# Kernel optimization log

Measured on AMD Instinct MI355X. Metric: run time of the kernel, lower is better.

Reference implementation:

```python
import math
import functools
import jax
import jax.numpy as jnp
from jax import lax
import numpy as np

D_MODEL = 1024
BATCH = 8
SEQ = 2048
DEPTH = 2
DEC_BATCH = 128
DEC_SEQ = 4
PAST_LEN = 2048
PAGE_SIZE = 128

N_META = 16
BLOCK = 128
D_FF = 2816
EPS = 1e-6
FOX_HEADS = 4
FOX_HD = 64
FOX_W = FOX_HEADS * FOX_HD
SSD_HEADS = 8
SSD_HD = 64
SSD_W = SSD_HEADS * SSD_HD
SSD_GROUPS = 2
SSD_STATE = 64
SSD_CONV = 4
SSD_CONV_DIM = SSD_W + 2 * SSD_GROUPS * SSD_STATE
GLA_HEADS = 4
GLA_DK = 32
GLA_DV = 64
GLA_KW = GLA_HEADS * GLA_DK
GLA_W = GLA_HEADS * GLA_DV
GLA_RANK = 16
GLA_TAU = 16.0
D_MIX = FOX_W + SSD_W + GLA_W
IN_SIZES = (FOX_W, FOX_W, FOX_W, FOX_HEADS, SSD_W, SSD_CONV_DIM, SSD_HEADS,
            GLA_KW, GLA_KW, GLA_W, GLA_RANK, GLA_W)
N_IN = sum(IN_SIZES)
IN_SPLITS = tuple(int(v) for v in np.cumsum(IN_SIZES)[:-1])


def rmsnorm(x, g):
    xf = x.astype(jnp.float32)
    y = xf * lax.rsqrt(jnp.mean(xf * xf, axis=-1, keepdims=True) + EPS)
    return (y * g.astype(jnp.float32)).astype(x.dtype)


def swiglu(x, w_in, w_out):
    g, u = jnp.split(x @ w_in, 2, axis=-1)
    return (jax.nn.silu(g) * u) @ w_out


def causal_conv(u, buf, w, bias):
    width = w.shape[0]
    full = jnp.concatenate([buf.astype(u.dtype), u], axis=1)
    out = lax.conv_general_dilated(full, w[:, None, :].astype(u.dtype), window_strides=(1,),
                                   padding='VALID', dimension_numbers=('NWC', 'WIO', 'NWC'),
                                   feature_group_count=u.shape[-1])
    return jax.nn.silu(out + bias), full[:, full.shape[1] - (width - 1):]


def fox_block(q, k, v, fq, fk, qpos, kpos):
    s = jnp.einsum('bqhd,bkhd->bhqk', q, k).astype(jnp.float32) * (FOX_HD ** -0.5)
    s = s + (jnp.transpose(fq, (0, 2, 1))[..., :, None] - jnp.transpose(fk, (0, 2, 1))[..., None, :])
    s = jnp.where(kpos[None, :] <= qpos[:, None], s, -jnp.inf)
    p = jax.nn.softmax(s, axis=-1).astype(v.dtype)
    return jnp.einsum('bhqk,bkhd->bqhd', p, v)


def fox_prompt(q, k, v, logf):
    b, t = q.shape[0], q.shape[1]
    F = jnp.cumsum(logf.astype(jnp.float32), axis=1)
    pos = jnp.arange(t)
    o_meta = fox_block(q[:, :N_META], k[:, :N_META], v[:, :N_META], F[:, :N_META], F[:, :N_META],
                       pos[:N_META], pos[:N_META])
    nb = (t - N_META) // BLOCK
    qb = jnp.swapaxes(q[:, N_META:].reshape(b, nb, BLOCK, FOX_HEADS, FOX_HD), 0, 1)
    fb = jnp.swapaxes(F[:, N_META:].reshape(b, nb, BLOCK, FOX_HEADS), 0, 1)
    pb = pos[N_META:].reshape(nb, BLOCK)
    o = lax.map(lambda a: fox_block(a[0], k, v, a[1], F, a[2], pos), (qb, fb, pb))
    o = jnp.swapaxes(o, 0, 1).reshape(b, nb * BLOCK, FOX_HEADS, FOX_HD)
    return jnp.concatenate([o_meta, o], axis=1)


def fox_sample(q, k, v, logf, k_past, v_past, logf_past):
    kk = jnp.concatenate([k_past.astype(k.dtype), k], axis=1)
    vv = jnp.concatenate([v_past.astype(v.dtype), v], axis=1)
    F = jnp.cumsum(jnp.concatenate([logf_past.astype(jnp.float32), logf.astype(jnp.float32)], axis=1), axis=1)
    p_len = k_past.shape[1]
    pos = jnp.arange(kk.shape[1])
    return fox_block(q, kk, vv, F[:, p_len:], F, pos[p_len:], pos)


def ssd_chunks(xdt, da, bh, ch, h, chunk):
    b, L = xdt.shape[0], xdt.shape[1]
    nc = L // chunk
    tri = jnp.tril(jnp.ones((chunk, chunk), dtype=bool))

    def blocks(a):
        return jnp.swapaxes(a.reshape((b, nc, chunk) + a.shape[2:]), 0, 1)

    def step(hc, inp):
        xc, dac, bc, cc = inp
        cs = jnp.cumsum(dac, axis=1)
        seg = jnp.where(tri[None, :, :, None], cs[:, :, None, :] - cs[:, None, :, :], -jnp.inf)
        w_ts = jnp.einsum('bthn,bshn->btsh', cc, bc) * jnp.exp(seg)
        y = jnp.einsum('btsh,bshp->bthp', w_ts, xc) + jnp.einsum('bthn,bhpn->bthp', cc, hc) * jnp.exp(cs)[..., None]
        end = cs[:, -1]
        hc = hc * jnp.exp(end)[:, :, None, None] + jnp.einsum('bshn,bsh,bshp->bhpn', bc, jnp.exp(end[:, None] - cs), xc)
        return hc, y

    h, ys = lax.scan(step, h, (blocks(xdt), blocks(da), blocks(bh), blocks(ch)))
    return jnp.swapaxes(ys, 0, 1).reshape(xdt.shape), h


def ssd_mix(x, dt, a, bm, cm, h0, segments):
    f32 = jnp.float32
    rep = SSD_HEADS // SSD_GROUPS
    xdt = x.astype(f32) * dt[..., None]
    da = dt * a
    bh = jnp.repeat(bm.astype(f32), rep, axis=2)
    ch = jnp.repeat(cm.astype(f32), rep, axis=2)
    h = h0.astype(f32)
    ys, start = [], 0
    for length, chunk in segments:
        sl = slice(start, start + length)
        y, h = ssd_chunks(xdt[:, sl], da[:, sl], bh[:, sl], ch[:, sl], h, chunk)
        ys.append(y)
        start += length
    return jnp.concatenate(ys, axis=1), h


def gla_chunks(q, k, v, g, s, chunk):
    b, L = q.shape[0], q.shape[1]
    nc = L // chunk
    tri = jnp.tril(jnp.ones((chunk, chunk), dtype=bool))

    def blocks(a):
        return jnp.swapaxes(a.reshape((b, nc, chunk) + a.shape[2:]), 0, 1)

    def step(sc, inp):
        qc, kc, vc, gc = inp
        bc = jnp.cumsum(gc, axis=1)
        diff = jnp.where(tri[None, :, :, None, None], bc[:, :, None] - bc[:, None, :], -jnp.inf)
        att = jnp.einsum('bthk,bshk,btshk->btsh', qc, kc, jnp.exp(diff))
        o = jnp.einsum('btsh,bshv->bthv', att, vc) + jnp.einsum('bthk,bhkv->bthv', qc * jnp.exp(bc), sc)
        last = bc[:, -1]
        sc = sc * jnp.exp(last)[..., None] + jnp.einsum('bshk,bshv->bhkv', kc * jnp.exp(last[:, None] - bc), vc)
        return sc, o

    s, os_ = lax.scan(step, s, (blocks(q), blocks(k), blocks(v), blocks(g)))
    return jnp.swapaxes(os_, 0, 1).reshape(v.shape), s


def gla_mix(q, k, v, g, s0, segments):
    f32 = jnp.float32
    q, k, v, g = q.astype(f32), k.astype(f32), v.astype(f32), g.astype(f32)
    s = s0.astype(f32)
    os_, start = [], 0
    for length, chunk in segments:
        sl = slice(start, start + length)
        o, s = gla_chunks(q[:, sl], k[:, sl], v[:, sl], g[:, sl], s, chunk)
        os_.append(o)
        start += length
    return jnp.concatenate(os_, axis=1), s


def trunk_layer(x, lp, conv_buf, h0, s0, segments, fox_fn):
    f32 = jnp.float32
    b, t = x.shape[0], x.shape[1]
    x = x + 0.5 * swiglu(rmsnorm(x, lp['ffn1_norm']), lp['ffn1_w_in'], lp['ffn1_w_out'])
    h = rmsnorm(x, lp['mix_norm'])
    fq, fk, fv, ff, sz, sxbc, sdt, gq, gk, gv, glr, gg = jnp.split(h @ lp['w_mix_in'], IN_SPLITS, axis=-1)
    fq = rmsnorm(fq.reshape(b, t, FOX_HEADS, FOX_HD), lp['fox_q_norm'])
    fk = rmsnorm(fk.reshape(b, t, FOX_HEADS, FOX_HD), lp['fox_k_norm'])
    fv = fv.reshape(b, t, FOX_HEADS, FOX_HD)
    logf = jax.nn.log_sigmoid((ff + lp['fox_f_bias']).astype(f32))
    fox_o = fox_fn(fq, fk, fv, logf).reshape(b, t, FOX_W)
    xbc, conv_new = causal_conv(sxbc, conv_buf, lp['ssd_conv_w'], lp['ssd_conv_b'])
    sx, sb, sc = jnp.split(xbc, (SSD_W, SSD_W + SSD_GROUPS * SSD_STATE), axis=-1)
    sx = sx.reshape(b, t, SSD_HEADS, SSD_HD)
    dt = jax.nn.softplus((sdt + lp['ssd_dt_bias']).astype(f32))
    a = -jnp.exp(lp['ssd_a_log'].astype(f32))
    y, h_new = ssd_mix(sx, dt, a, sb.reshape(b, t, SSD_GROUPS, SSD_STATE),
                       sc.reshape(b, t, SSD_GROUPS, SSD_STATE), h0, segments)
    y = (y + sx.astype(f32) * lp['ssd_d'].astype(f32)[:, None]).astype(x.dtype)
    y = y.reshape(b, t, SSD_W) * jax.nn.silu(sz)
    ssd_o = rmsnorm(y.reshape(b, t, SSD_GROUPS, SSD_W // SSD_GROUPS),
                    lp['ssd_norm'].reshape(SSD_GROUPS, SSD_W // SSD_GROUPS)).reshape(b, t, SSD_W)
    glog = jax.nn.log_sigmoid((glr @ lp['gla_w_gate'] + lp['gla_gate_bias']).astype(f32)) / GLA_TAU
    go, s_new = gla_mix(gq.reshape(b, t, GLA_HEADS, GLA_DK) * (GLA_DK ** -0.5),
                        gk.reshape(b, t, GLA_HEADS, GLA_DK), gv.reshape(b, t, GLA_HEADS, GLA_DV),
                        glog.reshape(b, t, GLA_HEADS, GLA_DK), s0, segments)
    gla_o = rmsnorm(go.astype(x.dtype), lp['gla_norm']).reshape(b, t, GLA_W) * jax.nn.silu(gg)
    x = x + jnp.concatenate([fox_o, ssd_o, gla_o], axis=-1) @ lp['w_mix_out']
    x = x + 0.5 * swiglu(rmsnorm(x, lp['ffn2_norm']), lp['ffn2_w_in'], lp['ffn2_w_out'])
    return x, (fk, fv, logf, conv_new, h_new, s_new)


def setup_inputs(seed: int = 0) -> dict:
    key = jax.random.key(seed)
    keys = iter(jax.random.split(key, 48))
    f32 = jnp.float32

    def nrm(shape, scale=1.0):
        return jax.random.normal(next(keys), shape, f32) * scale

    def gain(shape):
        return 1.0 + nrm(shape, 0.02)

    n_pages = PAST_LEN // PAGE_SIZE
    n_used = DEC_BATCH * n_pages
    n_pool = n_used + n_used // 4
    page_table = jax.random.permutation(next(keys), n_pool)[:n_used].reshape(DEC_BATCH, n_pages).astype(jnp.int32)
    dt0 = jnp.exp(jax.random.uniform(next(keys), (DEPTH, SSD_HEADS), f32, math.log(1e-3), math.log(1e-1)))
    ssd_dt_bias = dt0 + jnp.log(-jnp.expm1(-dt0))
    return {
        'x_prompt': nrm((BATCH, SEQ, D_MODEL)),
        'x_sample': nrm((DEC_BATCH, DEC_SEQ, D_MODEL)),
        'cache_fox_k': nrm((DEPTH, n_pool, PAGE_SIZE, FOX_HEADS, FOX_HD)),
        'cache_fox_v': nrm((DEPTH, n_pool, PAGE_SIZE, FOX_HEADS, FOX_HD)),
        'cache_fox_logf': jax.nn.log_sigmoid(nrm((DEPTH, n_pool, PAGE_SIZE, FOX_HEADS)) + 3.0),
        'state_ssm': nrm((DEPTH, DEC_BATCH, SSD_HEADS, SSD_HD, SSD_STATE), 0.1),
        'state_conv': nrm((DEPTH, DEC_BATCH, SSD_CONV - 1, SSD_CONV_DIM)),
        'state_gla': nrm((DEPTH, DEC_BATCH, GLA_HEADS, GLA_DK, GLA_DV), 0.3),
        'page_table': page_table,
        'meta_tokens': nrm((N_META, D_MODEL)),
        'ffn1_norm': gain((DEPTH, D_MODEL)),
        'ffn1_w_in': nrm((DEPTH, D_MODEL, 2 * D_FF), D_MODEL ** -0.5),
        'ffn1_w_out': nrm((DEPTH, D_FF, D_MODEL), D_FF ** -0.5),
# ... rest of the reference not shown
```

## Files before the change

kernel.hip:

```cpp
#include <hip/hip_runtime.h>
#include <cstdio>
#include <cstdint>

constexpr int D_MODEL = 1024, BATCH = 8, SEQ = 2048, DEPTH = 2, DEC_BATCH = 128, DEC_SEQ = 4, PAST = 2048, PAGE = 128, NPAGES = 16, NPOOL = 2560;
constexpr int N_META = 16, TP = N_META + SEQ;
constexpr int D_FF = 2816;
constexpr float EPS = 1e-6f;
constexpr int N_IN = 2844, LDMI = 2848;
constexpr int C_FQ = 0, C_FK = 256, C_FV = 512, C_FF = 768, C_SZ = 772, C_XBC = 1284, C_DT = 2052, C_GQ = 2060, C_GK = 2188, C_GV = 2316, C_LR = 2572, C_GG = 2588;
constexpr int N_MAIN = 2816, CM_SZ = 768, CM_XBC = 1280, CM_GQ = 2048, CM_GK = 2176, CM_GV = 2304, CM_GG = 2560;
__host__ __device__ constexpr int main2ref(int c) { return c < 768 ? c : (c < 2048 ? c + 4 : (c < 2560 ? c + 12 : c + 28)); }
__host__ __device__ constexpr int small2ref(int j) { return j < 4 ? C_FF + j : (j < 12 ? C_DT + (j - 4) : (j < 28 ? C_LR + (j - 12) : -1)); }
constexpr int MP = BATCH * SEQ, MS = DEC_BATCH * DEC_SEQ, R_S = MP, R_META = MP + MS, M_REAL = R_META + N_META, M_PAD = 17152;
constexpr size_t O_YP = 0;
constexpr size_t O_YS = O_YP + (size_t)BATCH * SEQ * D_MODEL;
constexpr size_t O_KP = O_YS + (size_t)MS * D_MODEL;
constexpr size_t O_VP = O_KP + (size_t)DEPTH * BATCH * TP * 256;
constexpr size_t O_LFP = O_VP + (size_t)DEPTH * BATCH * TP * 256;
constexpr size_t O_SSMP = O_LFP + (size_t)DEPTH * BATCH * TP * 4;
constexpr size_t O_CONVP = O_SSMP + (size_t)DEPTH * BATCH * 8 * 64 * 64;
constexpr size_t O_GLAP = O_CONVP + (size_t)DEPTH * BATCH * 3 * 768;
constexpr size_t O_KS = O_GLAP + (size_t)DEPTH * BATCH * 4 * 32 * 64;
constexpr size_t O_VS = O_KS + (size_t)DEPTH * MS * 256;
constexpr size_t O_LFS = O_VS + (size_t)DEPTH * MS * 256;
// ... 1163 lines not shown
    for (int u = blockIdx.x; u < 11 * 16; u += gridDim.x) {
        const int rt = u >> 4, ct = u & 15, row0 = MP + 48 * rt, col0 = 64 * ct;
        const int ra = row0 + (tid >> 4), col = col0 + (tid & 15) * 4; const bool hasb = (tid >> 4) < 16;
        GAS f4* xpa = (GAS f4*)(X + (size_t)ra * 1024 + col); GAS f4* xpb = (GAS f4*)(X + (size_t)(ra + 32) * 1024 + col);
        f4 xa = *xpa, xb = *xpb;
        const GAS bf16* ap0 = (const GAS bf16*)A + (size_t)(row0 + r32) * K + wave * KW + 8 * hi; const GAS bf16* ap1 = ap0 + (size_t)32 * K;
        const GAS bf16* bp0 = (const GAS bf16*)Bt + (size_t)(col0 + r32) * K + wave * KW + 8 * hi; const GAS bf16* bp1 = bp0 + (size_t)32 * K;
        f32x16 c00, c01, c10, c11;
#pragma unroll
        for (int i = 0; i < 16; ++i) { c00[i] = 0.f; c01[i] = 0.f; c10[i] = 0.f; c11[i] = 0.f; }
        constexpr int QB = 4, NQ = (NS + QB - 1) / QB;
        bf16x8 fa0[2][QB], fa1[2][QB], fb0[2][QB], fb1[2][QB];
#define EGR_LOAD(buf, bat) do { \
            _Pragma("unroll") for (int j = 0; j < QB; ++j) if ((bat) * QB + j < NS) fa0[buf][j] = *(const GAS bf16x8*)(ap0 + ((bat) * QB + j) * 16); \
            _Pragma("unroll") for (int j = 0; j < QB; ++j) if ((bat) * QB + j < NS) fb0[buf][j] = *(const GAS bf16x8*)(bp0 + ((bat) * QB + j) * 16); \
            _Pragma("unroll") for (int j = 0; j < QB; ++j) if ((bat) * QB + j < NS) fa1[buf][j] = *(const GAS bf16x8*)(ap1 + ((bat) * QB + j) * 16); \
            _Pragma("unroll") for (int j = 0; j < QB; ++j) if ((bat) * QB + j < NS) fb1[buf][j] = *(const GAS bf16x8*)(bp1 + ((bat) * QB + j) * 16); } while (0)
#define EGR_MMA(buf, bat) do { _Pragma("unroll") for (int j = 0; j < QB; ++j) if ((bat) * QB + j < NS) { \
            c00 = __builtin_amdgcn_mfma_f32_32x32x16_bf16(fa0[buf][j], fb0[buf][j], c00, 0, 0, 0); c01 = __builtin_amdgcn_mfma_f32_32x32x16_bf16(fa0[buf][j], fb1[buf][j], c01, 0, 0, 0); \
            c10 = __builtin_amdgcn_mfma_f32_32x32x16_bf16(fa1[buf][j], fb0[buf][j], c10, 0, 0, 0); c11 = __builtin_amdgcn_mfma_f32_32x32x16_bf16(fa1[buf][j], fb1[buf][j], c11, 0, 0, 0); } } while (0)
        EGR_LOAD(0, 0);
#pragma unroll
        for (int bat = 0; bat < NQ; ++bat) {
            if (bat + 1 < NQ) { if ((bat + 1) & 1) EGR_LOAD(1, bat + 1); else EGR_LOAD(0, bat + 1); }
            if (bat & 1) EGR_MMA(1, bat); else EGR_MMA(0, bat);
        }
#undef EGR_LOAD
#undef EGR_MMA
        LAS float* red = (LAS float*)lds + wave * 4096;
#pragma unroll
        for (int i = 0; i < 16; ++i) { red[crow(i, hi) * 64 + r32] = c00[i]; red[crow(i, hi) * 64 + 32 + r32] = c01[i]; red[(32 + crow(i, hi)) * 64 + r32] = c10[i]; red[(32 + crow(i, hi)) * 64 + 32 + r32] = c11[i]; }
        __syncthreads();
        const LAS float* rp = (const LAS float*)lds + (tid >> 4) * 64 + (tid & 15) * 4;
        f4 sa = *(const LAS f4*)rp, sb = *(const LAS f4*)(rp + 32 * 64);
#pragma unroll
        for (int w = 1; w < 8; ++w) { sa += *(const LAS f4*)(rp + w * 4096); sb += *(const LAS f4*)(rp + w * 4096 + 32 * 64); }
        __syncthreads();
#pragma unroll
        for (int hb = 0; hb < 2; ++hb) {
            if (hb == 1 && !hasb) break;
            const int row = hb ? ra + 32 : ra; f4 x = hb ? xb : xa; const f4 acc = hb ? sb : sa;
            x[0] += acc[0] * scale; x[1] += acc[1] * scale; x[2] += acc[2] * scale; x[3] += acc[3] * scale;
            *(hb ? xpb : xpa) = x;
            *(GAS la::u2v*)(XB + (size_t)row * 1024 + col) = (la::u2v){fa::cvtpk(x[0], x[1]), fa::cvtpk(x[2], x[3])};
            const float ss = fa::row16_sum((x[0] * x[0] + x[1] * x[1]) + (x[2] * x[2] + x[3] * x[3]));
            if ((tid & 15) == 0) SSQP[(size_t)row * 16 + ct] = ss;
            if (final_ && row < R_META) *(GAS f4*)(out + O_YS + (size_t)(row - R_S) * 1024 + col) = x;
        }
    }
}
}

namespace sm {
using fa::bf16x8; using fa::f32x16; using fa::crow;
__device__ __forceinline__ void smalls_gemm(const bf16* XB, const bf16* Wt, const float* SSQP, float* MI, float* LF, const float* fbias, float* out, int l, LAS unsigned char* lds, int tid, int u0, int ustep, int uend) {
    const int lane = tid & 63, wave = __builtin_amdgcn_readfirstlane(tid >> 6), r32 = lane & 31, hi = lane >> 5;
    constexpr int NU = (M_REAL + 31) / 32;
    const GAS bf16* bp = (const GAS bf16*)Wt + (size_t)r32 * 1024 + wave * 128 + 8 * hi;
    const GAS bf16* ap = (const GAS bf16*)XB + (size_t)r32 * 1024 + wave * 128 + 8 * hi;
    bf16x8 fa_[8], fb_[8];
    if (u0 < uend) {
#pragma unroll
        for (int j = 0; j < 8; ++j) fa_[j] = *(const GAS bf16x8*)(ap + (size_t)u0 * 32 * 1024 + 16 * j);
#pragma unroll
        for (int j = 0; j < 8; ++j) fb_[j] = *(const GAS bf16x8*)(bp + 16 * j); }
    for (int u = u0; u < uend; u += ustep) {
        const int row0 = 32 * u;
        f32x16 c;
#pragma unroll
        for (int i = 0; i < 16; ++i) c[i] = 0.f;
#pragma unroll
        for (int j = 0; j < 8; ++j) c = __builtin_amdgcn_mfma_f32_32x32x16_bf16(fa_[j], fb_[j], c, 0, 0, 0);
        if (u + ustep < uend) {
#pragma unroll
            for (int j = 0; j < 8; ++j) fa_[j] = *(const GAS bf16x8*)(ap + (size_t)(u + ustep) * 32 * 1024 + 16 * j); }
        const float rs = pg8::rstd_of(SSQP, row0 + (tid >> 4));
        LAS float* red = (LAS float*)lds + wave * 1024;
#pragma unroll
        for (int i = 0; i < 16; ++i) red[crow(i, hi) * 32 + r32] = c[i];
        __syncthreads();
        const int rr = tid >> 4, c0 = (tid & 15) * 2; const int row = row0 + rr;
        float v0 = 0.f, v1 = 0.f;
#pragma unroll
        for (int w = 0; w < 8; ++w) { v0 += ((const LAS float*)lds)[w * 1024 + rr * 32 + c0]; v1 += ((const LAS float*)lds)[w * 1024 + rr * 32 + c0 + 1]; }
        __syncthreads();
        v0 *= rs; v1 *= rs;
        if (c0 < 28) { MI[(size_t)row * LDMI + small2ref(c0)] = v0; MI[(size_t)row * LDMI + small2ref(c0 + 1)] = v1; }
        if (c0 < 4 && row < M_REAL) {
            const float x0 = v0 + fbias[c0], x1 = v1 + fbias[c0 + 1];
            const float l0 = fminf(x0, 0.f) - log1pf(__expf(-fabsf(x0))), l1 = fminf(x1, 0.f) - log1pf(__expf(-fabsf(x1)));
            LF[(size_t)row * 4 + c0] = l0; LF[(size_t)row * 4 + c0 + 1] = l1;
            if (row < MP) { float* o = out + O_LFP + ((size_t)(l * BATCH + (row >> 11)) * TP + 16 + (row & 2047)) * 4 + c0; o[0] = l0; o[1] = l1; }
            else if (row < R_META) { float* o = out + O_LFS + ((size_t)l * MS + (row - R_S)) * 4 + c0; o[0] = l0; o[1] = l1; }
            else for (int cc = 0; cc < BATCH; ++cc) { float* o = out + O_LFP + ((size_t)(l * BATCH + cc) * TP + (row - R_META)) * 4 + c0; o[0] = l0; o[1] = l1; }
        }
    }
}
}

struct Args { const float* in[31]; float* out; unsigned char* ws; int ph_lo, ph_hi; };

__device__ __forceinline__ void transpose_item(const float* W, int ldw, int K, const float* g, bf16* WT, int mapkind, int nblk, int item, LAS float* scr, int lane) {
    const int kb = item / nblk, nb = item % nblk, k0 = 64 * kb, n0 = 32 * nb;
    const int kr = lane >> 3, n4 = (lane & 7) * 4;
    const int nd = n0 + n4;
    int src;
    if (mapkind == 1) { const int pn = nd >> 8, s = nd & 255; src = s < 128 ? 128 * pn + s : 2816 + 128 * pn + (s - 128); }
    else if (mapkind == 2) { const int pn = nd >> 8, sl = nd & 255; src = pn < 3 ? 256 * pn + 64 * ((sl >> 5) & 3) + 32 * (sl >> 7) + (sl & 31) : main2ref(nd); if (src >= ldw) src = -1; }
    else if (mapkind == 3) src = small2ref(nd);
    else src = nd < ldw ? nd : -1;
    typedef float f4t __attribute__((ext_vector_type(4)));
    f4t wv[8];
#pragma unroll
    for (int i = 0; i < 8; ++i) wv[i] = __builtin_nontemporal_load((const f4t*)(W + (size_t)(k0 + kr + 8 * i) * ldw + (src >= 0 ? src : 0)));
#pragma unroll
    for (int i = 0; i < 8; ++i) { const int kk = kr + 8 * i; const float gv = g ? g[k0 + kk] : 1.f;
#pragma unroll
        for (int e = 0; e < 4; ++e) scr[kk * 33 + n4 + e] = src >= 0 ? wv[i][e] * gv : 0.f; }
    LDS_WAIT();
    const int c = lane & 7;
#pragma unroll
    for (int j = 0; j < 4; ++j) { const int n = (lane >> 3) + 8 * j; const LAS float* s = scr + (8 * c) * 33 + n;
        v4u o; o.x = pk2(s[0 * 33], s[1 * 33]); o.y = pk2(s[2 * 33], s[3 * 33]); o.z = pk2(s[4 * 33], s[5 * 33]); o.w = pk2(s[6 * 33], s[7 * 33]);
        *(v4u*)(WT + (size_t)(n0 + n) * K + k0 + 8 * c) = o; }
    LDS_WAIT();
}

template <class T> __device__ __forceinline__ T* as_global(T* p) { return (T*)(__attribute__((address_space(1))) T*)p; }
__device__ __forceinline__ int tid_now(int wave_s) { int t; asm volatile("v_mbcnt_lo_u32_b32 %0, -1, 0\n\tv_mbcnt_hi_u32_b32 %0, -1, %0" : "=v"(t)); return t | (wave_s << 6); }
__global__ void __launch_bounds__(NWAVES * 64, 2) fwd(Args args) {
    extern __shared__ __attribute__((aligned(16))) unsigned char lds[];
    volatile LAS unsigned* MISC = (volatile LAS unsigned*)((LAS unsigned char*)lds + MISC_OFF);
    if (threadIdx.x < 32) MISC[threadIdx.x] = 0u;
    __syncthreads();
    XcdBarrier bar = xcd_barrier_post((unsigned*)(args.ws + WS_CTL) + CW_BAR, MISC + 8);
    volatile LAS unsigned long long* PT = (volatile LAS unsigned long long*)((LAS unsigned char*)lds + MISC_OFF + 256);
    if (threadIdx.x < 31) PT[threadIdx.x] = (unsigned long long)args.in[threadIdx.x];
    __syncthreads();
#define INP(i) ((const float*)(const GAS float*)PT[i])
    const int lo = args.ph_lo, hi = args.ph_hi;
    const int wave_s = __builtin_amdgcn_readfirstlane((int)threadIdx.x >> 6);
    int ph = 0;
#define BUF(name, off) float* name = (float*)(ws_ + (off))
#define BUFH(name, off) bf16* name = (bf16*)(ws_ + (off))
#define PHASE_BEGIN_R(R) if (lo <= ph && ph < hi) for (int rep_ = 0; rep_ < (R); ++rep_) { GAS unsigned char* wsg_ = (GAS unsigned char*)args.ws; GAS float* outg_ = (GAS float*)args.out; int tid = tid_now(wave_s); asm volatile("" : "+s"(wsg_), "+s"(outg_)); unsigned char* ws_ = (unsigned char*)wsg_;         \
        const int lane = tid & 63, wave = tid >> 6; const int gw = blockIdx.x * NWAVES + wave, NGW = gridDim.x * NWAVES; float* smem = (float*)lds; float* out = (float*)outg_; (void)lane; (void)wave; (void)gw; (void)NGW; (void)smem; (void)out; \
        BUF(X, WS_X); BUFH(XB, WS_XB); BUF(SSQP, WS_SSQ); BUFH(HB, WS_HB); BUFH(MIXB, WS_MIXB); BUF(MI, WS_MI); BUF(QN, WS_QN); BUF(KN, WS_KN); BUF(LF, WS_LF); BUF(FC, WS_FC); BUF(FCS, WS_FCS); \
        BUF(XBC, WS_XBC); BUF(DTB, WS_DT); BUF(GLOG, WS_GLOG); BUF(YS, WS_YS); BUF(GO, WS_GO); BUFH(QF, WS_QF); BUFH(KF, WS_KF); BUFH(VT, WS_VT); BUF(SSQH, WS_SSQH); BUFH(XC, WS_XC); BUFH(MIB, WS_MIB); (void)MIB; (void)QF; (void)KF; (void)VT; (void)SSQH; (void)XC; \
        (void)X; (void)XB; (void)SSQP; (void)HB; (void)MIXB; (void)MI; (void)QN; (void)KN; (void)LF; (void)FC; (void)FCS; (void)XBC; (void)DTB; (void)GLOG; (void)YS; (void)GO;
#define PHASE_END_R(R) if (ph + 1 < hi || rep_ + 1 < (R)) xcd_barrier(bar, tid_now(wave_s)); } ++ph;
#define PHASE_BEGIN PHASE_BEGIN_R(1)
#define PHASE_END PHASE_END_R(1)
#define WT_(l, off) ((bf16*)(ws_ + WS_WT + (size_t)(l) * WL_SIZE + (off)))

#define CONVERT_ITEM(it_, scr_, ln_) do { constexpr int I1 = 16 * 176, I2 = 44 * 32, I3 = 16 * 88, I4 = 16 * 32, I7 = 16, IL = 2 * I1 + 2 * I2 + I3 + I4 + I7; static_assert(IL == 10384, "item space"); \
        const int lw = (it_) / IL; int r = (it_) % IL; \
        if (r < I1) { transpose_item(INP(11) + (size_t)lw * 1024 * 5632, 5632, 1024, INP(10) + lw * 1024, WT_(lw, WL_W1), 1, 176, r, scr_, ln_); break; } r -= I1; \
        if (r < I2) { transpose_item(INP(12) + (size_t)lw * 2816 * 1024, 1024, 2816, nullptr, WT_(lw, WL_W2), 0, 32, r, scr_, ln_); break; } r -= I2; \
        if (r < I3) { transpose_item(INP(14) + (size_t)lw * 1024 * N_IN, N_IN, 1024, INP(13) + lw * 1024, WT_(lw, WL_W3), 2, 88, r, scr_, ln_); break; } r -= I3; \
        if (r < I4) { transpose_item(INP(27) + (size_t)lw * 1024 * 1024, 1024, 1024, nullptr, WT_(lw, WL_W4), 0, 32, r, scr_, ln_); break; } r -= I4; \
        if (r < I1) { transpose_item(INP(29) + (size_t)lw * 1024 * 5632, 5632, 1024, INP(28) + lw * 1024, WT_(lw, WL_W5), 1, 176, r, scr_, ln_); break; } r -= I1; \
        if (r < I2) { transpose_item(INP(30) + (size_t)lw * 2816 * 1024, 1024, 2816, nullptr, WT_(lw, WL_W6), 0, 32, r, scr_, ln_); break; } r -= I2; \
        transpose_item(INP(14) + (size_t)lw * 1024 * N_IN, N_IN, 1024, INP(13) + lw * 1024, WT_(lw, WL_W7), 3, 1, r, scr_, ln_); } while (0)
#define CONVERT_RANGE(lo_, hi_, gwv_, ngwv_) do { const int tn_ = tid_now(wave_s); const int lnr_ = tn_ & 63; LAS float* scrr_ = (LAS float*)((LAS unsigned char*)lds + wave_s * 16384); \
        for (int itr_ = (lo_) + (gwv_); itr_ < (hi_); itr_ += (ngwv_)) CONVERT_ITEM(itr_, scrr_, lnr_); } while (0)
#define CONVERT_TAIL(lo_, hi_, first_) do { if (gridDim.x == 256) { if ((int)blockIdx.x >= (first_)) CONVERT_RANGE(lo_, hi_, ((int)blockIdx.x - (first_)) * NWAVES + wave_s, (256 - (first_)) * NWAVES); } \
        else CONVERT_RANGE(lo_, hi_, (int)blockIdx.x * NWAVES + wave_s, (int)gridDim.x * NWAVES); } while (0)
    PHASE_BEGIN_R(R_P0)
        CONVERT_RANGE(0, 2816, gw, NGW);
        for (int i = blockIdx.x * 512 + tid; i < 2 * 12288; i += gridDim.x * 512) { const int j = i % 12288;
            if (i < 12288) { const int bh = j / 384, sl = (j % 384) >> 3, ch = j & 7; *(v4u*)(KF + ((size_t)bh * 2112 + 16 + sl) * 64 + ch * 8) = (v4u){0u, 0u, 0u, 0u}; }
            else { const int bh = j / 384, d = (j % 384) / 6, ch = j % 6; *(v4u*)(VT + ((size_t)bh * 64 + d) * 2112 + 16 + ch * 8) = (v4u){0u, 0u, 0u, 0u}; } }
        for (int r0 = gw * 2; r0 < M_PAD; r0 += NGW * 2) {
            float4 v[2][4];
#pragma unroll
            for (int q = 0; q < 2; ++q) { const int r = r0 + q;
                const float* src = r < MP ? INP(0) + (size_t)r * 1024 : r < R_META ? INP(1) + (size_t)(r - R_S) * 1024 : r < M_REAL ? INP(9) + (size_t)(r - R_META) * 1024 : nullptr;
#pragma unroll
                for (int j = 0; j < 4; ++j) v[q][j] = src ? ((const float4*)src)[lane + 64 * j] : make_float4(0.f, 0.f, 0.f, 0.f); }
#pragma unroll
            for (int q = 0; q < 2; ++q) { const int r = r0 + q;
                float4* o = (float4*)(X + (size_t)r * 1024) + lane; uint2* ob = (uint2*)(XB + (size_t)r * 1024) + lane; float s = 0.f;
#pragma unroll
                for (int j = 0; j < 4; ++j) { const float4 w = v[q][j]; if (r >= MP) o[64 * j] = w; ob[64 * j] = make_uint2(pk2(w.x, w.y), pk2(w.z, w.w)); s += (w.x * w.x + w.y * w.y) + (w.z * w.z + w.w * w.w); }
                s = wave_sum(s);
                if (lane < 16) SSQP[(size_t)r * 16 + lane] = lane == 0 ? s : 0.f;
                if (r >= M_REAL) { uint2* m = (uint2*)(MIXB + (size_t)r * 1024) + lane;
#pragma unroll
                    for (int j = 0; j < 4; ++j) m[64 * j] = make_uint2(0u, 0u); } }
        }
    PHASE_END_R(R_P0)

    for (int l = 0; l < DEPTH; ++l) {
#define mix_norm (INP(13) + l * 1024)
#define fox_q_norm (INP(15) + l * 64)
#define fox_k_norm (INP(16) + l * 64)
#define fox_f_bias (INP(17) + l * 4)
#define conv_w (INP(18) + l * 4 * 768)
#define conv_b (INP(19) + l * 768)
#define dt_bias (INP(20) + l * 8)
#define a_log (INP(21) + l * 8)
#define ssd_d (INP(22) + l * 8)
#define ssd_norm (INP(23) + l * 512)
#define w_gate (INP(24) + l * 16 * 128)
#define gate_bias (INP(25) + l * 128)
#define gla_norm (INP(26) + l * 64)
#define cache_k (INP(2))
#define cache_v (INP(3))
#define cache_lf (INP(4))
#define state_ssm (INP(5) + (size_t)l * DEC_BATCH * 8 * 4096)
#define state_conv (INP(6) + (size_t)l * DEC_BATCH * 3 * 768)
#define state_gla (INP(7) + (size_t)l * DEC_BATCH * 4 * 2048)
#define pt ((const int*)INP(8))
        for (int half = 0; half < 2; ++half) {
            PHASE_BEGIN_R(R_G1) { pg8::Gemm g{XB, WT_(l, half ? WL_W5 : WL_W1), M_PAD, 5632, 1024}; pg8::StaticOrder S; S.init(M_PAD, 5632, (int)gridDim.x, (int)blockIdx.x);
                pg8::EpiSwiglu E{HB, SSQP}; pg8::gemm_phase<pg8::EpiSwiglu, pg8::StaticOrder, true, true>((LAS unsigned char*)lds, g, S, E, tid);
                if (l == 0 && half == 0) {
                    if (gridDim.x == 256) { if (blockIdx.x >= 194) CONVERT_RANGE(2816, 4224, ((int)blockIdx.x - 194) * NWAVES + wave_s, 62 * NWAVES); }
                    else CONVERT_RANGE(2816, 4224, (int)blockIdx.x * NWAVES + wave_s, (int)gridDim.x * NWAVES); }
                if (l == 0 && half == 1) CONVERT_TAIL(8960, 10368, 194);
                if (l == 1 && half == 0) CONVERT_TAIL(10384 + 2816, 10384 + 4224, 194);
                if (l == 1 && half == 1) CONVERT_TAIL(10384 + 8960, 10384 + 10368, 194);
                } PHASE_END_R(R_G1)
            PHASE_BEGIN { pg8::Gemm g{HB, WT_(l, half ? WL_W6 : WL_W2), MP, 1024, 2816}; pg8::StaticOrder S; S.init(MP, 1024, (int)gridDim.x, (int)blockIdx.x);
                pg8::EpiResid E{(const GAS float*)nullptr, X, XB, SSQP, 0.5f, out, (l == DEPTH - 1 && half == 1) ? 1 : 0};     pg8::gemm_phase<pg8::EpiResid, pg8::StaticOrder, true, true>((LAS unsigned char*)lds, g, S, E, tid);
                eg::egemm_resid<2816, 8>(HB, WT_(l, half ? WL_W6 : WL_W2), X, XB, SSQP, 0.5f, out, (l == DEPTH - 1 && half == 1) ? 1 : 0, (LAS unsigned char*)lds, tid_now(wave_s));
                if (l == 0 && half == 0) {
                    if (gridDim.x == 256) { if (blockIdx.x >= 176) { CONVERT_RANGE(4224, 5632, ((int)blockIdx.x - 176) * NWAVES + wave_s, 80 * NWAVES); CONVERT_RANGE(10368, 10384, ((int)blockIdx.x - 176) * NWAVES + wave_s, 80 * NWAVES); } }
                    else { CONVERT_RANGE(4224, 5632, (int)blockIdx.x * NWAVES + wave_s, (int)gridDim.x * NWAVES); CONVERT_RANGE(10368, 10384, (int)blockIdx.x * NWAVES + wave_s, (int)gridDim.x * NWAVES); } }     } PHASE_END
            if (half == 1) break;

            PHASE_BEGIN_R(R_G3) { pg8::Gemm g{XB, WT_(l, WL_W3), M_PAD, N_MAIN, 1024}; pg8::StaticOrder S; S.init(M_PAD, N_MAIN, (int)gridDim.x, (int)blockIdx.x);
                pg8::EpiMix E{MI, MIB, SSQP, QF, KF, VT, fox_q_norm, fox_k_norm, fox_f_bias, LF, out, l}; pg8::gemm_phase<pg8::EpiMix, pg8::StaticOrder, true, true>((LAS unsigned char*)lds, g, S, E, tid);
                {
                    constexpr int NUS = (M_REAL + 31) / 32; int u0 = blockIdx.x, us = gridDim.x, ue = NUS;
                    if (gridDim.x == 256) { if (blockIdx.x >= 225) { u0 = (int)blockIdx.x - 225; us = 31; ue = 310; } else { u0 = 310 + (int)blockIdx.x; us = 1024; } }
                    sm::smalls_gemm(XB, WT_(l, WL_W7), SSQP, MI, LF, fox_f_bias, out, l, (LAS unsigned char*)lds, tid_now(wave_s), u0, us, ue); }
                if (l == 0) {
                    if (gridDim.x == 256) { if (blockIdx.x >= 225) CONVERT_RANGE(5632, 6144, ((int)blockIdx.x - 225) * NWAVES + wave_s, 31 * NWAVES); }
                    else CONVERT_RANGE(5632, 6144, (int)blockIdx.x * NWAVES + wave_s, (int)gridDim.x * NWAVES); } } PHASE_END_R(R_G3)
            PHASE_BEGIN
            {
                typedef float f4v __attribute__((ext_vector_type(4)));
                LAS float* lrs = (LAS float*)((LAS unsigned char*)lds + wave * 1024);
                for (int blk = gw; blk < (NGW == 2048 ? 2048 : 2048 + 2); blk += NGW) {
                    const bool isP = blk < 2048; const int bb = blk >> 8, i0 = isP ? 8 * (blk & 255) : 8 * (blk - 2048);
                    const int rowb = isP ? bb * 2048 + i0 : R_META + i0;
                    f4v u[3][11];
#pragma unroll
                    for (int j = 0; j < 11; ++j) { const int i = i0 + j - 3; int pr;
                        if (isP) pr = i >= 0 ? bb * 2048 + i : R_META + 16 + i; else pr = i >= 0 ? R_META + i : -1;
#pragma unroll
                        for (int k = 0; k < 3; ++k) { const uint2 w = *(const uint2*)(MIB + (size_t)(pr >= 0 ? pr : 0) * N_MAIN + CM_XBC + 4 * (lane + 64 * k));
                            const f4v v = (f4v){__uint_as_float(w.x << 16), __uint_as_float(w.x & 0xffff0000u), __uint_as_float(w.y << 16), __uint_as_float(w.y & 0xffff0000u)}; u[k][j] = pr >= 0 ? v : (f4v){0.f, 0.f, 0.f, 0.f}; } }
                    const f4v lrv = lane < 32 ? *(const f4v*)(MI + (size_t)(rowb + (lane >> 2)) * LDMI + C_LR + 4 * (lane & 3)) : (f4v){0.f, 0.f, 0.f, 0.f};
                    const float dtr = MI[(size_t)(rowb + (lane >> 3)) * LDMI + C_DT + (lane & 7)];
                    if (lane < 32) *(LAS f4v*)(lrs + (lane >> 2) * 16 + 4 * (lane & 3)) = lrv;
                    DTB[(size_t)(rowb + (lane >> 3)) * 8 + (lane & 7)] = softplusf(dtr + dt_bias[lane & 7]);
#pragma unroll
                    for (int k = 0; k < 3; ++k) { const int col = 4 * (lane + 64 * k);
                        const f4v w0 = *(const f4v*)(conv_w + col), w1 = *(const f4v*)(conv_w + 768 + col), w2 = *(const f4v*)(conv_w + 2 * 768 + col), w3 = *(const f4v*)(conv_w + 3 * 768 + col), bs = *(const f4v*)(conv_b + col);
#pragma unroll
                        for (int j = 0; j < 8; ++j) { const f4v o = w3 * u[k][j + 3] + w2 * u[k][j + 2] + w1 * u[k][j + 1] + w0 * u[k][j] + bs;
                            *(uint2*)(XC + (size_t)(rowb + j) * 768 + col) = make_uint2(fa::cvtpk(pg8::silu_fast(o[0]), pg8::silu_fast(o[1])), fa::cvtpk(pg8::silu_fast(o[2]), pg8::silu_fast(o[3]))); } }
                    LDS_WAIT();
                    float wc0[16], wc1[16];
#pragma unroll
                    for (int r = 0; r < 16; ++r) { wc0[r] = w_gate[r * 128 + lane]; wc1[r] = w_gate[r * 128 + 64 + lane]; }
                    const float gb0 = gate_bias[lane], gb1 = gate_bias[64 + lane];
#pragma unroll
                    for (int j = 0; j < 8; ++j) { float a0 = gb0, a1 = gb1;
#pragma unroll
                        for (int r4 = 0; r4 < 4; ++r4) { const f4v x = *(const LAS f4v*)(lrs + j * 16 + 4 * r4);
                            a0 += x[0] * wc0[4 * r4] + x[1] * wc0[4 * r4 + 1] + x[2] * wc0[4 * r4 + 2] + x[3] * wc0[4 * r4 + 3]; a1 += x[0] * wc1[4 * r4] + x[1] * wc1[4 * r4 + 1] + x[2] * wc1[4 * r4 + 2] + x[3] * wc1[4 * r4 + 3]; }
                        GLOG[(size_t)(rowb + j) * 128 + lane] = (fminf(a0, 0.f) - __logf(1.0f + __expf(-fabsf(a0)))) * (1.0f / 16.0f);
                        GLOG[(size_t)(rowb + j) * 128 + 64 + lane] = (fminf(a1, 0.f) - __logf(1.0f + __expf(-fabsf(a1)))) * (1.0f / 16.0f); }
                    LDS_WAIT();
                }
                if (NGW == 2048 && gw < 16) {
                    const int m = gw, row = R_META + m;
                    f4v um[3][4];
#pragma unroll
                    for (int j = 0; j < 4; ++j) { const int i = m + j - 3;
#pragma unroll
                        for (int k = 0; k < 3; ++k) { const uint2 w = *(const uint2*)(MIB + (size_t)(R_META + (i >= 0 ? i : 0)) * N_MAIN + CM_XBC + 4 * (lane + 64 * k));
                            const f4v v = (f4v){__uint_as_float(w.x << 16), __uint_as_float(w.x & 0xffff0000u), __uint_as_float(w.y << 16), __uint_as_float(w.y & 0xffff0000u)}; um[k][j] = i >= 0 ? v : (f4v){0.f, 0.f, 0.f, 0.f}; } }
                    if (lane < 8) DTB[(size_t)row * 8 + lane] = softplusf(MI[(size_t)row * LDMI + C_DT + lane] + dt_bias[lane]);
#pragma unroll
                    for (int k = 0; k < 3; ++k) { const int col = 4 * (lane + 64 * k);
                        const f4v w0 = *(const f4v*)(conv_w + col), w1 = *(const f4v*)(conv_w + 768 + col), w2 = *(const f4v*)(conv_w + 2 * 768 + col), w3 = *(const f4v*)(conv_w + 3 * 768 + col), bs = *(const f4v*)(conv_b + col);
                        const f4v o = w3 * um[k][3] + w2 * um[k][2] + w1 * um[k][1] + w0 * um[k][0] + bs;
                        *(uint2*)(XC + (size_t)row * 768 + col) = make_uint2(fa::cvtpk(pg8::silu_fast(o[0]), pg8::silu_fast(o[1])), fa::cvtpk(pg8::silu_fast(o[2]), pg8::silu_fast(o[3]))); }
                    float a0 = gate_bias[lane], a1 = gate_bias[64 + lane];
#pragma unroll
                    for (int r = 0; r < 16; ++r) { const float x = MI[(size_t)row * LDMI + C_LR + r]; a0 += x * w_gate[r * 128 + lane]; a1 += x * w_gate[r * 128 + 64 + lane]; }
                    GLOG[(size_t)row * 128 + lane] = (fminf(a0, 0.f) - __logf(1.0f + __expf(-fabsf(a0)))) * (1.0f / 16.0f);
                    GLOG[(size_t)row * 128 + 64 + lane] = (fminf(a1, 0.f) - __logf(1.0f + __expf(-fabsf(a1)))) * (1.0f / 16.0f);
                }
            }
            PHASE_END
            PHASE_BEGIN_R(R_MIX)
            {
                volatile LAS unsigned* qslot = (volatile LAS unsigned*)((LAS unsigned char*)lds + MISC_OFF + 64);
                unsigned* qhead = (unsigned*)(ws_ + WS_CTL) + CW_Q + 64 * l + 8 * rep_;
                constexpr int U_SSDP = 0, U_GLAP = 64, U_SAMP = 96, U_PATT = 224, U_META = 480, U_END = 481;
                for (;;) {
                    __syncthreads();
                    if (tid == 0) *qslot = atomicAdd(qhead, 1u);
                    __syncthreads();
                    const int u = (int)*qslot;
                    constexpr int N_CVU = (10384 + 15) / 16;
                    if (u >= U_END) {
                        if (l != 0 || u >= U_END + N_CVU) break;
                        const int j = 16 * (u - U_END) + 2 * wave_s; LAS float* scrq_ = (LAS float*)((LAS unsigned char*)lds + wave_s * 16384); const int lnq_ = tid_now(wave_s) & 63;
                        for (int e = 0; e < 2; ++e) { const int jj = j + e; if (jj < 10384) { const int itq_ = jj < 2816 ? 6144 + jj : jj < 5632 ? 10384 + (jj - 2816) : jj < 10368 ? 14608 + (jj - 5632) : 20752 + (jj - 10368); CONVERT_ITEM(itq_, scrq_, lnq_); } }
                        continue;
                    }
                    int tidu = tid; asm volatile("" : "+v"(tidu));
                    if (u < U_GLAP) {
                        const int b = u >> 3, h = u & 7;
                        la::ssd_prompt_unit(b, h, (const GAS bf16*)MIB, (const GAS bf16*)XC, (const GAS float*)DTB, -expf(a_log[h]), ssd_d[h], (GAS bf16*)MIXB, (GAS float*)SSQH, (GAS float*)(out + O_SSMP + ((size_t)(l * BATCH + b) * 8 + h) * 4096), (LAS unsigned char*)lds, tidu);
                    } else if (u < U_SAMP) {
                        const int b = (u - U_GLAP) >> 2, h = (u - U_GLAP) & 3;
                        la::gla_prompt_unit(b, h, (const GAS bf16*)MIB, (const GAS float*)GLOG, (const GAS float*)gla_norm, (GAS bf16*)MIXB, (GAS float*)(out + O_GLAP + ((size_t)(l * BATCH + b) * 4 + h) * 2048), (LAS unsigned char*)lds, tidu);
                    } else if (u < U_META) {
                        const int k = u - U_SAMP;
                        const int su = k < 64 ? k : ((k >= 160 && k < 224) ? k - 96 : -1);
                        if (su >= 0) {
                            eu::sample_unit(su, l, MI, cache_k, cache_v, cache_lf, pt, state_ssm, state_conv, state_gla, fox_q_norm, fox_k_norm, fox_f_bias, conv_w, conv_b, dt_bias, a_log, ssd_d, ssd_norm,
                                            w_gate, gate_bias, gla_norm, MIXB, out, (LAS unsigned char*)lds, tidu);
                        } else {
                            const int j = k < 160 ? k - 64 : k - 128; fa::fox_prompt_unit((j & 31) >> 2, j & 3, 7 - (j >> 5), QF, KF, VT, LF, MIXB, (LAS unsigned char*)lds, tidu);
                        }
                    } else {
                        eu::meta_unit(MI, fox_q_norm, fox_k_norm, fox_f_bias, MIXB, (LAS unsigned char*)lds, tidu);
                    }
                }
            }
            PHASE_END_R(R_MIX)
            PHASE_BEGIN
                { const float4 gn0 = *(const float4*)(ssd_norm + lane * 4), gn1 = *(const float4*)(ssd_norm + 256 + lane * 4);
                for (int i0 = gw * 4; i0 < MP + 16; i0 += NGW * 4) {
                    const int r0 = i0 < MP ? i0 : i0 + (R_META - MP);
                    uint2 w[4][2]; float4 q[4][2];
#pragma unroll
                    for (int j = 0; j < 4; ++j) { const size_t r = (size_t)(r0 + j);
                        q[j][0] = *(const float4*)(SSQH + r * 8); q[j][1] = *(const float4*)(SSQH + r * 8 + 4);
                        w[j][0] = *(const uint2*)(MIXB + r * 1024 + 256 + lane * 4); w[j][1] = *(const uint2*)(MIXB + r * 1024 + 512 + lane * 4); }
#pragma unroll
                    for (int j = 0; j < 4; ++j) { const size_t r = (size_t)(r0 + j);
#pragma unroll
                        for (int g = 0; g < 2; ++g) { const float4 qq = q[j][g]; const float rs = rsqrtf((qq.x + qq.y + qq.z + qq.w) * (1.f / 256.f) + EPS); const float4 gn = g ? gn1 : gn0; const uint2 ww = w[j][g];
                            const float y0 = __uint_as_float(ww.x << 16) * rs * gn.x, y1 = __uint_as_float(ww.x & 0xffff0000u) * rs * gn.y, y2 = __uint_as_float(ww.y << 16) * rs * gn.z, y3 = __uint_as_float(ww.y & 0xffff0000u) * rs * gn.w;
                            *(uint2*)(MIXB + r * 1024 + 256 + g * 256 + lane * 4) = make_uint2(pk2(y0, y1), pk2(y2, y3)); } }
                } }
            PHASE_END
            PHASE_BEGIN { pg8::Gemm g{MIXB, WT_(l, WL_W4), MP, 1024, 1024}; pg8::StaticOrder S; S.init(MP, 1024, (int)gridDim.x, (int)blockIdx.x);
                pg8::EpiResid E{(const GAS float*)nullptr, X, XB, SSQP, 1.0f, out, 0}; pg8::gemm_phase<pg8::EpiResid, pg8::StaticOrder, true, true>((LAS unsigned char*)lds, g, S, E, tid);
                eg::egemm_resid<1024, 8>(MIXB, WT_(l, WL_W4), X, XB, SSQP, 1.0f, out, 0, (LAS unsigned char*)lds, tid_now(wave_s)); } PHASE_END
        }
    }
}

extern "C" void kernel_launch(void* const* d_in, const int* in_sizes, int n_in, void* d_out, int out_size, void* d_ws, size_t ws_size, hipStream_t stream) {
    static int grid = 0;
    if (grid == 0) {
        if (n_in != 31 || out_size != (int)O_END || ws_size < WS_END) { fprintf(stderr, "kernel_launch: unexpected sizes n_in %d out %d ws %zu (need %zu)\n", n_in, out_size, ws_size, (size_t)WS_END); grid = -1; return; }
        int dev = 0, cus = 0;
        if (hipGetDevice(&dev) != hipSuccess || hipDeviceGetAttribute(&cus, hipDeviceAttributeMultiprocessorCount, dev) != hipSuccess) { grid = -1; return; }
        if (hipFuncSetAttribute((const void*)fwd, hipFuncAttributeMaxDynamicSharedMemorySize, LDS_BYTES) != hipSuccess) { fprintf(stderr, "kernel_launch: hipFuncSetAttribute failed\n"); grid = -1; return; }
        (void)hipGetLastError();
        grid = cus;
    }
    if (grid < 0) return;
    (void)hipMemsetAsync((char*)d_ws + WS_CTL, 0, CTL_ZERO_BYTES, stream);
    Args a{};
    for (int i = 0; i < 31; ++i) a.in[i] = (const float*)d_in[i];
    a.out = (float*)d_out; a.ws = (unsigned char*)d_ws; a.ph_lo = 0; a.ph_hi = 1000;
    hipLaunchKernelGGL(fwd, dim3(grid), dim3(NWAVES * 64), LDS_BYTES, stream, a);
}
```

Measured before the change: 1.993 ms.

## Fold SSD grouped-RMSNorm pass into mixer work queue with completion counter

Removes the separate grid-wide phase that applied the SSD grouped RMSNorm to the mixer output. That work now runs as extra dynamic work-queue units at the end of the mixer phase. Each SSD prompt unit increments an agent-scope counter after a release fence, and the norm units spin on that counter until all 64 SSD units are done. This drops one grid barrier and lets the norm overlap with the tail of the other mixer units. The cost is added spin-waiting, a bounded spin whose timeout could silently skip the wait, and a dependence on the counter being reset correctly between runs.

Result: no change. 1.985 ms (-0.4%).

```diff
diff --git a/kernel.hip b/kernel.hip
--- a/kernel.hip
+++ b/kernel.hip
@@ -1489,7 +1489,7 @@
             PHASE_BEGIN_R(R_MIX)
             {
                 volatile LAS unsigned* qslot = (volatile LAS unsigned*)((LAS unsigned char*)lds + MISC_OFF + 64);
-                unsigned* qhead = (unsigned*)(ws_ + WS_CTL) + CW_Q + 64 * l + 8 * rep_;
+                unsigned* qhead = (unsigned*)(ws_ + WS_CTL) + CW_Q + 64 * l + 8 * rep_; unsigned* ssd_done = qhead + 4;
                 constexpr int U_SSDP = 0, U_GLAP = 64, U_SAMP = 96, U_PATT = 224, U_META = 480, U_END = 481;
                 for (;;) {
                     __syncthreads();
@@ -1498,7 +1498,32 @@
                     const int u = (int)*qslot;
                     constexpr int N_CVU = (10384 + 15) / 16;
                     if (u >= U_END) {
-                        if (l != 0 || u >= U_END + N_CVU) break;
+                        const int nfill = l == 0 ? N_CVU : 0;
+                        if (u >= U_END + nfill) {
+                            const int pj = u - U_END - nfill; if (pj >= 129) break;
+                            if (tid == 0) { unsigned sp = 0u;
+                                while (__hip_atomic_load(ssd_done, __ATOMIC_RELAXED, __HIP_MEMORY_SCOPE_AGENT) < 64u) { __builtin_amdgcn_s_sleep(16); if (++sp > (1u << 22)) break; }
+                                __builtin_amdgcn_fence(__ATOMIC_ACQUIRE, "agent"); asm volatile("s_waitcnt vmcnt(0)" ::: "memory"); }
+                            __syncthreads();
+                            const int ln = tid_now(wave_s) & 63;
+                            const float4 gn0 = *(const float4*)(ssd_norm + ln * 4), gn1 = *(const float4*)(ssd_norm + 256 + ln * 4);
+                            const int nst = pj < 128 ? 4 : (wave_s < 4 ? 1 : 0);
+                            for (int st = 0; st < nst; ++st) {
+                                const int r0 = pj < 128 ? pj * 128 + wave_s * 16 + 4 * st : R_META + 4 * wave_s;
+                                uint2 w[4][2]; float4 q[4][2];
+#pragma unroll
+                                for (int j = 0; j < 4; ++j) { const size_t r = (size_t)(r0 + j);
+                                    q[j][0] = *(const float4*)(SSQH + r * 8); q[j][1] = *(const float4*)(SSQH + r * 8 + 4);
+                                    w[j][0] = *(const uint2*)(MIXB + r * 1024 + 256 + ln * 4); w[j][1] = *(const uint2*)(MIXB + r * 1024 + 512 + ln * 4); }
+#pragma unroll
+                                for (int j = 0; j < 4; ++j) { const size_t r = (size_t)(r0 + j);
+#pragma unroll
+                                    for (int g = 0; g < 2; ++g) { const float4 qq = q[j][g]; const float rs = rsqrtf((qq.x + qq.y + qq.z + qq.w) * (1.f / 256.f) + EPS); const float4 gn = g ? gn1 : gn0; const uint2 ww = w[j][g];
+                                        const float y0 = __uint_as_float(ww.x << 16) * rs * gn.x, y1 = __uint_as_float(ww.x & 0xffff0000u) * rs * gn.y, y2 = __uint_as_float(ww.y << 16) * rs * gn.z, y3 = __uint_as_float(ww.y & 0xffff0000u) * rs * gn.w;
+                                        *(uint2*)(MIXB + r * 1024 + 256 + g * 256 + ln * 4) = make_uint2(pk2(y0, y1), pk2(y2, y3)); } }
+                            }
+                            continue;
+                        }
                         const int j = 16 * (u - U_END) + 2 * wave_s; LAS float* scrq_ = (LAS float*)((LAS unsigned char*)lds + wave_s * 16384); const int lnq_ = tid_now(wave_s) & 63;
                         for (int e = 0; e < 2; ++e) { const int jj = j + e; if (jj < 10384) { const int itq_ = jj < 2816 ? 6144 + jj : jj < 5632 ? 10384 + (jj - 2816) : jj < 10368 ? 14608 + (jj - 5632) : 20752 + (jj - 10368); CONVERT_ITEM(itq_, scrq_, lnq_); } }
                         continue;
@@ -1507,6 +1532,8 @@
                     if (u < U_GLAP) {
                         const int b = u >> 3, h = u & 7;
                         la::ssd_prompt_unit(b, h, (const GAS bf16*)MIB, (const GAS bf16*)XC, (const GAS float*)DTB, -expf(a_log[h]), ssd_d[h], (GAS bf16*)MIXB, (GAS float*)SSQH, (GAS float*)(out + O_SSMP + ((size_t)(l * BATCH + b) * 8 + h) * 4096), (LAS unsigned char*)lds, tidu);
+                        asm volatile("s_waitcnt vmcnt(0)" ::: "memory"); __syncthreads();
+                        if (tid_now(wave_s) == 0) { __builtin_amdgcn_fence(__ATOMIC_RELEASE, "agent"); asm volatile("s_waitcnt vmcnt(0)" ::: "memory"); __hip_atomic_fetch_add(ssd_done, 1u, __ATOMIC_RELAXED, __HIP_MEMORY_SCOPE_AGENT); }
                     } else if (u < U_SAMP) {
                         const int b = (u - U_GLAP) >> 2, h = (u - U_GLAP) & 3;
                         la::gla_prompt_unit(b, h, (const GAS bf16*)MIB, (const GAS float*)GLOG, (const GAS float*)gla_norm, (GAS bf16*)MIXB, (GAS float*)(out + O_GLAP + ((size_t)(l * BATCH + b) * 4 + h) * 2048), (LAS unsigned char*)lds, tidu);
@@ -1525,23 +1552,6 @@
                 }
             }
             PHASE_END_R(R_MIX)
-            PHASE_BEGIN
-                { const float4 gn0 = *(const float4*)(ssd_norm + lane * 4), gn1 = *(const float4*)(ssd_norm + 256 + lane * 4);
-                for (int i0 = gw * 4; i0 < MP + 16; i0 += NGW * 4) {
-                    const int r0 = i0 < MP ? i0 : i0 + (R_META - MP);
-                    uint2 w[4][2]; float4 q[4][2];
-#pragma unroll
-                    for (int j = 0; j < 4; ++j) { const size_t r = (size_t)(r0 + j);
-                        q[j][0] = *(const float4*)(SSQH + r * 8); q[j][1] = *(const float4*)(SSQH + r * 8 + 4);
-                        w[j][0] = *(const uint2*)(MIXB + r * 1024 + 256 + lane * 4); w[j][1] = *(const uint2*)(MIXB + r * 1024 + 512 + lane * 4); }
-#pragma unroll
-                    for (int j = 0; j < 4; ++j) { const size_t r = (size_t)(r0 + j);
-#pragma unroll
-                        for (int g = 0; g < 2; ++g) { const float4 qq = q[j][g]; const float rs = rsqrtf((qq.x + qq.y + qq.z + qq.w) * (1.f / 256.f) + EPS); const float4 gn = g ? gn1 : gn0; const uint2 ww = w[j][g];
-                            const float y0 = __uint_as_float(ww.x << 16) * rs * gn.x, y1 = __uint_as_float(ww.x & 0xffff0000u) * rs * gn.y, y2 = __uint_as_float(ww.y << 16) * rs * gn.z, y3 = __uint_as_float(ww.y & 0xffff0000u) * rs * gn.w;
-                            *(uint2*)(MIXB + r * 1024 + 256 + g * 256 + lane * 4) = make_uint2(pk2(y0, y1), pk2(y2, y3)); } }
-                } }
-            PHASE_END
             PHASE_BEGIN { pg8::Gemm g{MIXB, WT_(l, WL_W4), MP, 1024, 1024}; pg8::StaticOrder S; S.init(MP, 1024, (int)gridDim.x, (int)blockIdx.x);
                 pg8::EpiResid E{(const GAS float*)nullptr, X, XB, SSQP, 1.0f, out, 0}; pg8::gemm_phase<pg8::EpiResid, pg8::StaticOrder, true, true>((LAS unsigned char*)lds, g, S, E, tid);
                 eg::egemm_resid<1024, 8>(MIXB, WT_(l, WL_W4), X, XB, SSQP, 1.0f, out, 0, (LAS unsigned char*)lds, tid_now(wave_s)); } PHASE_END
```
